# Optimization experiments

Measured on AMD Instinct MI355X. Metric: run time of the kernel, lower is better.

Reference implementation:

```python
"""Hybrid bidirectional encoder trunk (2 layers) applied to two request groups with shared weights.

Inputs:
  x_prompt (BATCH, SEQ, D_MODEL), x_sample (DEC_BATCH, DEC_SEQ, D_MODEL)
  c_prompt (BATCH, D_MODEL), c_sample (DEC_BATCH, D_MODEL)  per-sequence conditioning
  followed by the learned parameters (shared by both groups).
Outputs: (y_prompt (BATCH, SEQ, D_MODEL), y_sample (DEC_BATCH, DEC_SEQ, D_MODEL)).

Layer pattern: even layers = [differential attention | GQA with qk-RMSNorm + 2-D axial rotary]
as parallel head groups behind one combined input projection and one output projection;
odd layers = 2-D neighbourhood attention with learned relative position bias.
Every token mixer and every channel mixer (gated MLP with centred depthwise conv) is a
pre-RMSNorm sub-layer modulated by adaLN shift/scale/gate from c. Final RMSNorm.
"""
import math
import jax, jax.numpy as jnp
from jax import lax

D_MODEL = 1024
BATCH = 2
SEQ = 16384
DEPTH = 2
DEC_BATCH = 8
DEC_SEQ = 2048

GRID_W = 64
HEAD_DIM = 64
N_EVEN = (DEPTH + 1) // 2
N_ODD = DEPTH // 2
DIFF_HEADS = 4
DIFF_VDIM = 2 * HEAD_DIM
GQA_HEADS = 8
GQA_KV_HEADS = 2
GQA_GROUP = GQA_HEADS // GQA_KV_HEADS
NA_HEADS = D_MODEL // HEAD_DIM
NA_KH_MAX = 8
NA_KW = 16
NA_BLOCK = GRID_W
DIFF_QK_W = DIFF_HEADS * 2 * HEAD_DIM
DIFF_V_W = DIFF_HEADS * DIFF_VDIM
GQA_Q_W = GQA_HEADS * HEAD_DIM
GQA_KV_W = GQA_KV_HEADS * HEAD_DIM
EVEN_SPLITS = [DIFF_QK_W, 2 * DIFF_QK_W, 2 * DIFF_QK_W + DIFF_V_W,
               2 * DIFF_QK_W + DIFF_V_W + GQA_Q_W,
               2 * DIFF_QK_W + DIFF_V_W + GQA_Q_W + GQA_KV_W]
EVEN_IN_W = 2 * DIFF_QK_W + DIFF_V_W + GQA_Q_W + 2 * GQA_KV_W
MIX_W = DIFF_V_W + GQA_Q_W
NA_W = NA_HEADS * HEAD_DIM
D_FF = 2816
CONV_W = 3
Q_BLOCK = 128
ROPE_THETA = 10000.0
EPS = 1e-6
SUBLN_EPS = 1e-5


def rmsnorm(x, g, eps=EPS):
    xf = x.astype(jnp.float32)
    y = xf * lax.rsqrt(jnp.mean(xf * xf, axis=-1, keepdims=True) + eps)
    return (y * g.astype(jnp.float32)).astype(x.dtype)


def rope_1d(seq, dim):
    inv = ROPE_THETA ** (-jnp.arange(0, dim, 2, dtype=jnp.float32) / dim)
    t = jnp.arange(seq, dtype=jnp.float32)
    return t[:, None] * inv[None, :]


def rope_axial(seq, dim):
    half = dim // 2
    inv = ROPE_THETA ** (-jnp.arange(0, half, 2, dtype=jnp.float32) / half)
    t = jnp.arange(seq, dtype=jnp.int32)
    row = (t // GRID_W).astype(jnp.float32)
    col = (t % GRID_W).astype(jnp.float32)
    return jnp.concatenate([row[:, None] * inv[None, :], col[:, None] * inv[None, :]], axis=-1)


def apply_rope(x, ang):
    shape = (ang.shape[0],) + (1,) * (x.ndim - 3) + (ang.shape[1],)
    cos = jnp.cos(ang).reshape(shape).astype(x.dtype)
    sin = jnp.sin(ang).reshape(shape).astype(x.dtype)
    x1, x2 = jnp.split(x, 2, axis=-1)
    return jnp.concatenate([x1 * cos - x2 * sin, x2 * cos + x1 * sin], axis=-1)


def even_mixer(h, w_in, w_out, lam_vec, subln_g, qk_g, layer_idx):
    """Parallel head groups: differential attention (A) | GQA with axial rotary (B)."""
    b, s, _ = h.shape
    nb = s // Q_BLOCK
    proj = h @ w_in
    qa, ka, va, qb, kb, vb = jnp.split(proj, EVEN_SPLITS, axis=-1)
    ang1 = rope_1d(s, HEAD_DIM)
    qa = apply_rope(qa.reshape(b, s, DIFF_HEADS, 2, HEAD_DIM), ang1)
    ka = apply_rope(ka.reshape(b, s, DIFF_HEADS, 2, HEAD_DIM), ang1)
    va = va.reshape(b, s, DIFF_HEADS, DIFF_VDIM)
    lambda_init = 0.8 - 0.6 * math.exp(-0.3 * layer_idx)
    lf = lam_vec.astype(jnp.float32)
    lam = jnp.exp(jnp.sum(lf[0] * lf[1])) - jnp.exp(jnp.sum(lf[2] * lf[3])) + lambda_init
    ang2 = rope_axial(s, HEAD_DIM)
    qb = apply_rope(rmsnorm(qb.reshape(b, s, GQA_KV_HEADS, GQA_GROUP, HEAD_DIM), qk_g[0]), ang2)
    kb = apply_rope(rmsnorm(kb.reshape(b, s, GQA_KV_HEADS, HEAD_DIM), qk_g[1]), ang2)
    vb = vb.reshape(b, s, GQA_KV_HEADS, HEAD_DIM)
    scale = HEAD_DIM ** -0.5

    def block(qs):
        qa_b, qb_b = qs
        sa = jnp.einsum('bqhcd,bkhcd->bhcqk', qa_b, ka).astype(jnp.float32) * scale
        pa = jax.nn.softmax(sa, axis=-1)
        pdiff = pa[:, :, 0] - lam * pa[:, :, 1]
        oa = jnp.einsum('bhqk,bkhe->bqhe', pdiff.astype(va.dtype), va)
        oa = rmsnorm(oa, subln_g, eps=SUBLN_EPS) * (1.0 - lambda_init)
        sb = jnp.einsum('bqngd,bknd->bngqk', qb_b, kb).astype(jnp.float32) * scale
        pb = jax.nn.softmax(sb, axis=-1)
        ob = jnp.einsum('bngqk,bknd->bqngd', pb.astype(vb.dtype), vb)
        return jnp.concatenate([oa.reshape(b, Q_BLOCK, DIFF_V_W),
                                ob.reshape(b, Q_BLOCK, GQA_Q_W)], axis=-1)

    qa_blk = qa.reshape(b, nb, Q_BLOCK, DIFF_HEADS, 2, HEAD_DIM).swapaxes(0, 1)
    qb_blk = qb.reshape(b, nb, Q_BLOCK, GQA_KV_HEADS, GQA_GROUP, HEAD_DIM).swapaxes(0, 1)
    o = lax.map(block, (qa_blk, qb_blk))
    o = o.swapaxes(0, 1).reshape(b, s, MIX_W)
    return o @ w_out


def na_indices(s):
    """Per-query neighbour indices (s, kh*NA_KW) and relative-bias indices."""
    rows = s // GRID_W
    kh = min(NA_KH_MAX, rows)
    t = jnp.arange(s, dtype=jnp.int32)
    r = t // GRID_W
    col = t % GRID_W
    rs = jnp.clip(r - kh // 2, 0, rows - kh)
    cs = jnp.clip(col - NA_KW // 2, 0, GRID_W - NA_KW)
    kr = rs[:, None, None] + jnp.arange(kh, dtype=jnp.int32)[None, :, None]
    kc = cs[:, None, None] + jnp.arange(NA_KW, dtype=jnp.int32)[None, None, :]
    idx = (kr * GRID_W + kc).reshape(s, kh * NA_KW)
    dr = kr - r[:, None, None] + (NA_KH_MAX - 1)
    dc = kc - col[:, None, None] + (NA_KW - 1)
    bias_idx = (dr * (2 * NA_KW - 1) + dc).reshape(s, kh * NA_KW)
    return idx, bias_idx


def odd_mixer(h, w_qkv, rpb, w_out):
    """2-D neighbourhood attention with learned per-head relative position bias."""
    b, s, _ = h.shape
    nb = s // NA_BLOCK
    qkv = (h @ w_qkv).reshape(b, s, 3, NA_HEADS, HEAD_DIM)
    q, k, v = qkv[:, :, 0], qkv[:, :, 1], qkv[:, :, 2]
    idx, bias_idx = na_indices(s)
    n_keys = idx.shape[-1]
    rpb_flat = rpb.reshape(NA_HEADS, -1)
    scale = HEAD_DIM ** -0.5

    def block(xs):
        q_b, idx_b, bidx_b = xs
        kg = jnp.take(k, idx_b, axis=1)
        vg = jnp.take(v, idx_b, axis=1)
        bias = rpb_flat[:, bidx_b].astype(jnp.float32)
        sc = jnp.einsum('bqhd,bqkhd->bhqk', q_b, kg).astype(jnp.float32) * scale + bias[None]
        p = jax.nn.softmax(sc, axis=-1)
        o = jnp.einsum('bhqk,bqkhd->bqhd', p.astype(v.dtype), vg)
        return o.reshape(b, NA_BLOCK, NA_W)

    q_blk = q.reshape(b, nb, NA_BLOCK, NA_HEADS, HEAD_DIM).swapaxes(0, 1)
    o = lax.map(block, (q_blk, idx.reshape(nb, NA_BLOCK, n_keys),
                        bias_idx.reshape(nb, NA_BLOCK, n_keys)))
    o = o.swapaxes(0, 1).reshape(b, s, NA_W)
    return o @ w_out


def conv_ffn(h, w_up, conv_w, conv_b, w_down):
    """Gated MLP with centred depthwise conv (width 3) over positions after the up-projection."""
    u = h @ w_up
    up = jnp.pad(u, ((0, 0), (1, 1), (0, 0)))
    u = up[:, :-2] * conv_w[0] + up[:, 1:-1] * conv_w[1] + up[:, 2:] * conv_w[2] + conv_b
    gate, val = jnp.split(u, 2, axis=-1)
    return (jax.nn.silu(gate) * val) @ w_down


def trunk(x, c, ada_w, ada_b, norm_g, even_w_in, even_w_out, diff_lambda, diff_subln_g,
          gqa_qk_g, odd_w_qkv, odd_rpb, odd_w_out, ffn_w_up, ffn_conv_w, ffn_conv_b,
          ffn_w_down, final_g):
    c_act = jax.nn.silu(c)
    for l in range(DEPTH):
        mod = c_act @ ada_w[l] + ada_b[l]
        sh1, sc1, g1, sh2, sc2, g2 = [m[:, None, :] for m in jnp.split(mod, 6, axis=-1)]
        h = rmsnorm(x, norm_g[l, 0]) * (1.0 + sc1) + sh1
        if l % 2 == 0:
            e = l // 2
            m = even_mixer(h, even_w_in[e], even_w_out[e], diff_lambda[e], diff_subln_g[e],
                           gqa_qk_g[e], l)
        else:
            o = l // 2
            m = odd_mixer(h, odd_w_qkv[o], odd_rpb[o], odd_w_out[o])
        x = x + g1 * m
        h = rmsnorm(x, norm_g[l, 1]) * (1.0 + sc2) + sh2
        x = x + g2 * conv_ffn(h, ffn_w_up[l], ffn_conv_w[l], ffn_conv_b[l], ffn_w_down[l])
    return rmsnorm(x, final_g)


def setup_inputs(seed: int = 0) -> dict:
    key = jax.random.key(seed)
    ks = jax.random.split(key, 20)
    D = D_MODEL

    def nrm(k, shape, scale):
        return jax.random.normal(k, shape, jnp.float32) * scale

    return {
        "x_prompt": nrm(ks[0], (BATCH, SEQ, D), 1.0),
        "x_sample": nrm(ks[1], (DEC_BATCH, DEC_SEQ, D), 1.0),
        "c_prompt": nrm(ks[2], (BATCH, D), 1.0),
        "c_sample": nrm(ks[3], (DEC_BATCH, D), 1.0),
        "ada_w": nrm(ks[4], (DEPTH, D, 6 * D), D ** -0.5),
        "ada_b": nrm(ks[5], (DEPTH, 6 * D), 0.02),
        "norm_g": 1.0 + nrm(ks[6], (DEPTH, 2, D), 0.02),
        "even_w_in": nrm(ks[7], (N_EVEN, D, EVEN_IN_W), D ** -0.5),
        "even_w_out": nrm(ks[8], (N_EVEN, MIX_W, D), MIX_W ** -0.5),
        "diff_lambda": nrm(ks[9], (N_EVEN, 4, HEAD_DIM), 0.1),
        "diff_subln_g": 1.0 + nrm(ks[10], (N_EVEN, DIFF_VDIM), 0.02),
        "gqa_qk_g": 1.0 + nrm(ks[11], (N_EVEN, 2, HEAD_DIM), 0.02),
        "odd_w_qkv": nrm(ks[12], (N_ODD, D, 3 * NA_W), D ** -0.5),
        "odd_rpb": nrm(ks[13], (N_ODD, NA_HEADS, 2 * NA_KH_MAX - 1, 2 * NA_KW - 1), 0.5),
        "odd_w_out": nrm(ks[14], (N_ODD, NA_W, D), NA_W ** -0.5),
        "ffn_w_up": nrm(ks[15], (DEPTH, D, 2 * D_FF), D ** -0.5),
        "ffn_conv_w": nrm(ks[16], (DEPTH, CONV_W, 2 * D_FF), CONV_W ** -0.5),
        "ffn_conv_b": nrm(ks[17], (DEPTH, 2 * D_FF), 0.02),
        "ffn_w_down": nrm(ks[18], (DEPTH, D_FF, D), D_FF ** -0.5),
        "final_g": 1.0 + nrm(ks[19], (D,), 0.02),
    }


def reference(x_prompt, x_sample, c_prompt, c_sample, ada_w, ada_b, norm_g, even_w_in,
              even_w_out, diff_lambda, diff_subln_g, gqa_qk_g, odd_w_qkv, odd_rpb, odd_w_out,
              ffn_w_up, ffn_conv_w, ffn_conv_b, ffn_w_down, final_g):
    y_prompt = trunk(x_prompt, c_prompt, ada_w, ada_b, norm_g, even_w_in, even_w_out,
                     diff_lambda, diff_subln_g, gqa_qk_g, odd_w_qkv, odd_rpb, odd_w_out,
                     ffn_w_up, ffn_conv_w, ffn_conv_b, ffn_w_down, final_g)
    y_sample = trunk(x_sample, c_sample, ada_w, ada_b, norm_g, even_w_in, even_w_out,
                     diff_lambda, diff_subln_g, gqa_qk_g, odd_w_qkv, odd_rpb, odd_w_out,
                     ffn_w_up, ffn_conv_w, ffn_conv_b, ffn_w_down, final_g)
    return (y_prompt, y_sample)
```

## Files before the change

### kernel.hip

```cpp
#include <hip/hip_runtime.h>
#include <hip/hip_cooperative_groups.h>
#include <cstdio>
namespace cg = cooperative_groups;

typedef unsigned short u16;
typedef __attribute__((ext_vector_type(8))) short bf16x8;
typedef __attribute__((ext_vector_type(16))) float f32x16;
typedef __attribute__((ext_vector_type(4))) unsigned u32x4;
typedef __attribute__((ext_vector_type(2))) unsigned u32x2;
typedef __attribute__((ext_vector_type(2))) float f32x2;
typedef __attribute__((ext_vector_type(2))) __bf16 bf16v2;

#define DI __device__ __forceinline__
#define MFMA(a, b, c) __builtin_amdgcn_mfma_f32_32x32x16_bf16((a), (b), (c), 0, 0, 0)

#ifndef ONE_LAUNCH
#define ONE_LAUNCH 1
#endif

constexpr int NTHR = 512;
constexpr int DM = 1024;
constexpr int NTOK = 49152;
constexpr int NTOK_P = 32768;
constexpr int SP = 16384, SS = 2048;
constexpr int DFF = 2816;
constexpr int QK0_LD = 1664;
constexpr int QK1_LD = 2048;
constexpr int NPHASE = 16;

constexpr size_t OFF_WT_IN = 0;
constexpr size_t OFF_WT_OUT0 = OFF_WT_IN + (size_t)2304 * 1024 * 2;
constexpr size_t OFF_WT_UP0 = OFF_WT_OUT0 + (size_t)1024 * 1024 * 2;
constexpr size_t OFF_WT_UP1 = OFF_WT_UP0 + (size_t)5632 * 1024 * 2;
constexpr size_t OFF_WT_DN0 = OFF_WT_UP1 + (size_t)5632 * 1024 * 2;
constexpr size_t OFF_WT_DN1 = OFF_WT_DN0 + (size_t)1024 * 2816 * 2;
constexpr size_t OFF_WT_QKV = OFF_WT_DN1 + (size_t)1024 * 2816 * 2;
constexpr size_t OFF_WT_OUT1 = OFF_WT_QKV + (size_t)3072 * 1024 * 2;
constexpr size_t OFF_MOD = OFF_WT_OUT1 + (size_t)1024 * 1024 * 2;
constexpr size_t OFF_CS1 = OFF_MOD + (size_t)2 * 10 * 6144 * 4;
constexpr size_t OFF_CS2 = OFF_CS1 + (size_t)16384 * 32 * 8;
constexpr size_t OFF_H = OFF_CS2 + (size_t)16384 * 32 * 8;
constexpr size_t OFF_BIG = OFF_H + (size_t)NTOK * 1024 * 2;
constexpr size_t BIG_BYTES = (size_t)NTOK * 3072 * 2;
constexpr size_t OFF_VT0 = OFF_BIG + (size_t)NTOK * QK0_LD * 2;
constexpr size_t OFF_VT1 = OFF_BIG + (size_t)NTOK * QK1_LD * 2;
constexpr size_t OFF_STASH = OFF_BIG + BIG_BYTES;
constexpr size_t STASH_PER_BLOCK = (size_t)8 * 64 * 64 * 4;
constexpr size_t OFF_BAR = OFF_STASH + 256 * STASH_PER_BLOCK;
constexpr size_t OFF_ZERO = OFF_BAR + 4096;
constexpr size_t WS_NEEDED = OFF_ZERO + 256;

constexpr int LDS_BYTES = 133120;
constexpr float QK_SCALE_LOG2 = 0.125f * 1.4426950408889634f;

__device__ const float INV1[32] = {1.000000000e+00f, 7.498942614e-01f, 5.623413324e-01f, 4.216965139e-01f, 3.162277639e-01f, 2.371373773e-01f, 1.778279394e-01f, 1.333521307e-01f, 1.000000015e-01f, 7.498941571e-02f, 5.623413250e-02f, 4.216965288e-02f, 3.162277490e-02f, 2.371373773e-02f, 1.778279431e-02f, 1.333521493e-02f, 9.999999776e-03f, 7.498941850e-03f, 5.623413250e-03f, 4.216964822e-03f, 3.162277630e-03f, 2.371373586e-03f, 1.778279431e-03f, 1.333521446e-03f, 1.000000047e-03f, 7.498942432e-04f, 5.623413017e-04f, 4.216965172e-04f, 3.162277571e-04f, 2.371373703e-04f, 1.778279402e-04f, 1.333521504e-04f};
__device__ const float INV2[16] = {1.000000000e+00f, 5.623413324e-01f, 3.162277639e-01f, 1.778279394e-01f, 1.000000015e-01f, 5.623413250e-02f, 3.162277490e-02f, 1.778279431e-02f, 9.999999776e-03f, 5.623413250e-03f, 3.162277630e-03f, 1.778279431e-03f, 1.000000047e-03f, 5.623413017e-04f, 3.162277571e-04f, 1.778279402e-04f};

struct Params {
  const float *x_prompt, *x_sample, *c_prompt, *c_sample, *ada_w, *ada_b, *norm_g, *even_w_in, *even_w_out,
      *diff_lambda, *diff_subln_g, *gqa_qk_g, *odd_w_qkv, *odd_rpb, *odd_w_out, *ffn_w_up, *ffn_conv_w,
      *ffn_conv_b, *ffn_w_down, *final_g;
  float* out;
  char* ws;
};

DI unsigned pk_bf16(float a, float b) {
  f32x2 v = {a, b};
  bf16v2 r = __builtin_convertvector(v, bf16v2);
  return __builtin_bit_cast(unsigned, r);
}
DI u16 to_bf16(float a) { return (u16)(pk_bf16(a, 0.f) & 0xffffu); }
DI float bf16_to_f(u16 v) { return __uint_as_float(((unsigned)v) << 16); }
DI void half_swap(u32x2& X, u32x2& Y) {
  typedef __attribute__((ext_vector_type(2))) unsigned u2_;
  const u2_ a = __builtin_amdgcn_permlane32_swap(X.x, Y.x, false, false);
  const u2_ b = __builtin_amdgcn_permlane32_swap(X.y, Y.y, false, false);
  X.x = a.x; Y.x = a.y; X.y = b.x; Y.y = b.y;
}
DI int opaque_tid() { int t = threadIdx.x; asm volatile("" : "+v"(t)); return t; }
DI float fexp2(float x) { return __builtin_amdgcn_exp2f(x); }
DI int swz(int row, int chunk) { return row * 128 + ((chunk ^ ((row >> 1) & 7)) << 4); }
DI int crow(int i, int h) { return (i & 3) + 8 * (i >> 2) + 4 * h; }
DI void seq_of_token(int t, int& bb, int& tokbase, int& S) {
  if (t < NTOK_P) { bb = t >> 14; tokbase = bb << 14; S = SP; }
  else { int u = (t - NTOK_P) >> 11; bb = 2 + u; tokbase = NTOK_P + (u << 11); S = SS; }
}
DI const float* xin_row(const Params& p, int t) {
  return (t < NTOK_P) ? (p.x_prompt + (size_t)t * DM) : (p.x_sample + (size_t)(t - NTOK_P) * DM);
}
DI int logical_index(int it) {
  const int G = gridDim.x, b = blockIdx.x;
  if ((G & 7) == 0) return it * G + (b & 7) * (G >> 3) + (b >> 3);
  return it * G + b;
}

DI void phase0_item(const Params& p, int item, char* lds) {
  const int tid = opaque_tid();
  if (item < 192) {
    const int l = item / 96, jc = item % 96;
    float* cact = (float*)lds;
    float* red = (float*)(lds + 40960);
    for (int e = tid; e < 10240; e += NTHR) {
      int bb = e >> 10, k = e & 1023;
      float c = (bb < 2) ? p.c_prompt[bb * 1024 + k] : p.c_sample[(bb - 2) * 1024 + k];
      cact[e] = c / (1.f + __expf(-c));
    }
    __syncthreads();
    const int col = tid & 63, kg = tid >> 6;
    float acc[10];
#pragma unroll
    for (int b = 0; b < 10; ++b) acc[b] = 0.f;
    const float* w = p.ada_w + (size_t)l * 1024 * 6144 + (size_t)(kg * 128) * 6144 + jc * 64 + col;
#pragma unroll 8
    for (int k = 0; k < 128; ++k) {
      float wv = w[(size_t)k * 6144];
#pragma unroll
      for (int b = 0; b < 10; ++b) acc[b] += cact[b * 1024 + kg * 128 + k] * wv;
    }
#pragma unroll
    for (int b = 0; b < 10; ++b) red[(kg * 10 + b) * 64 + col] = acc[b];
    __syncthreads();
    for (int e = tid; e < 640; e += NTHR) {
      int b = e >> 6, c = e & 63;
      float s = p.ada_b[l * 6144 + jc * 64 + c];
#pragma unroll
      for (int g = 0; g < 8; ++g) s += red[(g * 10 + b) * 64 + c];
      ((float*)(p.ws + OFF_MOD))[(l * 10 + b) * 6144 + jc * 64 + c] = s;
    }
    __syncthreads();
    return;
  }
  item -= 192;
  if (item < 6080) {
    const float* src; u16* dst; int K, N, perm = 0, tl;
    if (item < 576) { src = p.even_w_in; dst = (u16*)(p.ws + OFF_WT_IN); K = 1024; N = 2304; tl = item; }
    else if (item < 832) { src = p.even_w_out; dst = (u16*)(p.ws + OFF_WT_OUT0); K = 1024; N = 1024; tl = item - 576; }
    else if (item < 2240) { src = p.ffn_w_up; dst = (u16*)(p.ws + OFF_WT_UP0); K = 1024; N = 5632; perm = 1; tl = item - 832; }
    else if (item < 3648) { src = p.ffn_w_up + (size_t)1024 * 5632; dst = (u16*)(p.ws + OFF_WT_UP1); K = 1024; N = 5632; perm = 1; tl = item - 2240; }
    else if (item < 4352) { src = p.ffn_w_down; dst = (u16*)(p.ws + OFF_WT_DN0); K = 2816; N = 1024; tl = item - 3648; }
    else if (item < 5056) { src = p.ffn_w_down + (size_t)2816 * 1024; dst = (u16*)(p.ws + OFF_WT_DN1); K = 2816; N = 1024; tl = item - 4352; }
    else if (item < 5824) { src = p.odd_w_qkv; dst = (u16*)(p.ws + OFF_WT_QKV); K = 1024; N = 3072; tl = item - 5056; }
    else { src = p.odd_w_out; dst = (u16*)(p.ws + OFF_WT_OUT1); K = 1024; N = 1024; tl = item - 5824; }
    const int ntn = N >> 6;
    const int k0 = (tl / ntn) << 6, n0 = (tl % ntn) << 6;
    float* T = (float*)lds;
    const int a = tid >> 6, c = tid & 63;
#pragma unroll
    for (int i = 0; i < 8; ++i) {
      int kk = a + 8 * i;
      T[kk * 65 + c] = src[(size_t)(k0 + kk) * N + n0 + c];
    }
    __syncthreads();
#pragma unroll
    for (int i = 0; i < 8; ++i) {
      int nn = a + 8 * i;
      int n = n0 + nn;
      int row = n;
      if (perm) {
        if (n < DFF) row = ((n >> 7) << 8) + (n & 127);
        else { int n2 = n - DFF; row = ((n2 >> 7) << 8) + 128 + (n2 & 127); }
      }
      dst[(size_t)row * K + k0 + c] = to_bf16(T[c * 65 + nn]);
    }
    __syncthreads();
    return;
  }
  item -= 6080;
  {
#pragma unroll
    for (int i = 0; i < 8; ++i) {
      int e = item * 4096 + i * 512 + tid;
      int tab = e >> 19;
      int ee = e & 524287;
      int t = ee >> 5, j = ee & 31;
      float ang;
      if (tab == 0) ang = (float)t * INV1[j];
      else ang = (j < 16) ? (float)(t >> 6) * INV2[j] : (float)(t & 63) * INV2[j - 16];
      double rev = (double)ang * 0.15915494309189533577;
      double fr = rev - rint(rev);
      float f = (float)fr;
      f32x2 cs = {__builtin_amdgcn_cosf(f), __builtin_amdgcn_sinf(f)};
      ((f32x2*)(p.ws + (tab ? OFF_CS2 : OFF_CS1)))[ee] = cs;
    }
  }
}

DI void phase_ln(const Params& p, int layer, int sub, bool first, bool final_, const u16* M, int glayer, int goff) {
  const int tid = opaque_tid(), lane = tid & 63, w = tid >> 6;
  const float* gn = final_ ? p.final_g : (p.norm_g + (layer * 2 + sub) * 1024);
  const float* mod = (const float*)(p.ws + OFF_MOD);
  u16* H = (u16*)(p.ws + OFF_H);
  const int nw = gridDim.x * 8, gw = blockIdx.x * 8 + w;
  const int rows_per = (NTOK + nw - 1) / nw;
  const int r0 = gw * rows_per;
  const int r1 = (r0 + rows_per < NTOK) ? (r0 + rows_per) : NTOK;
  if (r0 >= r1) return;
  auto load_row = [&](int row, float4 (&v)[4], u32x2 (&mm)[4]) {
    const float* xr = first ? xin_row(p, row) : (p.out + (size_t)row * DM);
#pragma unroll
    for (int j = 0; j < 4; ++j) v[j] = *(const float4*)(xr + j * 256 + lane * 4);
    if (M) {
#pragma unroll
      for (int j = 0; j < 4; ++j) mm[j] = *(const u32x2*)(M + (size_t)row * DM + j * 256 + lane * 4);
    }
  };
  float4 pg[4], psh[4], pgm[4];
  int cur_bb = -1;
  float4 v[4], vn[4], vn2[4];
  u32x2 mm[4], mmn[4], mmn2[4];
#pragma unroll
  for (int j = 0; j < 4; ++j) {
    mm[j] = (u32x2){0u, 0u}; mmn[j] = (u32x2){0u, 0u}; mmn2[j] = (u32x2){0u, 0u};
    vn[j] = (float4){0.f, 0.f, 0.f, 0.f}; vn2[j] = (float4){0.f, 0.f, 0.f, 0.f};
  }
  load_row(r0, v, mm);
  if (r0 + 1 < r1) load_row(r0 + 1, vn, mmn);
  for (int row = r0; row < r1; ++row) {
    if (row + 2 < r1) load_row(row + 2, vn2, mmn2);
    int bb, tokbase, S;
    seq_of_token(row, bb, tokbase, S);
    if (bb != cur_bb) {
      cur_bb = bb;
      const float* mrow = mod + (layer * 10 + bb) * 6144 + sub * 3072;
      const float* grow = mod + (glayer * 10 + bb) * 6144 + goff;
#pragma unroll
      for (int j = 0; j < 4; ++j) {
        const int c = j * 256 + lane * 4;
        const float4 g = *(const float4*)(gn + c);
        if (final_) { pg[j] = g; psh[j] = (float4){0.f, 0.f, 0.f, 0.f}; }
        else {
          const float4 sh = *(const float4*)(mrow + c);
          const float4 sc = *(const float4*)(mrow + 1024 + c);
          pg[j] = (float4){g.x * (1.f + sc.x), g.y * (1.f + sc.y), g.z * (1.f + sc.z), g.w * (1.f + sc.w)};
          psh[j] = sh;
        }
        if (M) pgm[j] = *(const float4*)(grow + c);
      }
    }
    if (M) {
#pragma unroll
      for (int j = 0; j < 4; ++j) {
        const int c = j * 256 + lane * 4;
        v[j].x += pgm[j].x * __uint_as_float(mm[j].x << 16);
        v[j].y += pgm[j].y * __uint_as_float(mm[j].x & 0xffff0000u);
        v[j].z += pgm[j].z * __uint_as_float(mm[j].y << 16);
        v[j].w += pgm[j].w * __uint_as_float(mm[j].y & 0xffff0000u);
        if (!final_) *(float4*)(p.out + (size_t)row * DM + c) = v[j];
      }
    }
    float ss = 0.f;
#pragma unroll
    for (int j = 0; j < 4; ++j) ss += v[j].x * v[j].x + v[j].y * v[j].y + v[j].z * v[j].z + v[j].w * v[j].w;
#pragma unroll
    for (int o = 1; o < 64; o <<= 1) ss += __shfl_xor(ss, o);
    const float rstd = rsqrtf(ss * (1.f / 1024.f) + 1e-6f);
    if (final_) {
#pragma unroll
      for (int j = 0; j < 4; ++j) {
        float4 o4 = {v[j].x * rstd * pg[j].x, v[j].y * rstd * pg[j].y, v[j].z * rstd * pg[j].z, v[j].w * rstd * pg[j].w};
        *(float4*)(p.out + (size_t)row * DM + j * 256 + lane * 4) = o4;
      }
    } else {
#pragma unroll
      for (int j = 0; j < 4; ++j) {
        const int c = j * 256 + lane * 4;
        const float a0 = v[j].x * rstd * pg[j].x + psh[j].x;
        const float a1 = v[j].y * rstd * pg[j].y + psh[j].y;
        const float a2 = v[j].z * rstd * pg[j].z + psh[j].z;
        const float a3 = v[j].w * rstd * pg[j].w + psh[j].w;
        u32x2 o2 = {pk_bf16(a0, a1), pk_bf16(a2, a3)};
        *(u32x2*)(H + (size_t)row * DM + c) = o2;
      }
    }
#pragma unroll
    for (int j = 0; j < 4; ++j) { v[j] = vn[j]; mm[j] = mmn[j]; vn[j] = vn2[j]; mmn[j] = mmn2[j]; }
  }
}

template <bool SWAP>
DI void gemm_mainloop(f32x16 (&acc)[4][2], const u16* __restrict__ A, int lda, int rlo, int rhi,
                      const u16* __restrict__ B, int ldb, int K, char* lds, const u16* zero_line) {
  const int tid = opaque_tid(), lane = tid & 63, w = tid >> 6;
  const int wm = w >> 2, wn = w & 3;
  const int h = lane >> 5, r = lane & 31;
  const int lr = tid >> 3, lc = tid & 7;
#pragma unroll
  for (int mi = 0; mi < 4; ++mi)
#pragma unroll
    for (int ni = 0; ni < 2; ++ni)
#pragma unroll
      for (int i = 0; i < 16; ++i) acc[mi][ni][i] = 0.f;
  const int gch = (lc ^ ((lr >> 1) & 7)) * 8;
  const u16* ap = A + (ptrdiff_t)lr * lda + gch;
  const u16* bp = B + (ptrdiff_t)lr * ldb + gch;
  const int nk = K >> 6;
  typedef __attribute__((address_space(3))) unsigned lds_u32;
  auto glds = [&](int kt, int st) {
    char* as_ = lds + st * 65536 + tid * 16;
#pragma unroll
    for (int i = 0; i < 4; ++i) {
      const int rr = lr + 64 * i;
      const u16* srca = (rr >= rlo && rr < rhi) ? (ap + (ptrdiff_t)(64 * i) * lda + kt * 64) : (zero_line + lc * 8);
      __builtin_amdgcn_global_load_lds((const unsigned*)srca, (lds_u32*)(as_ + i * 8192), 16, 0, 0);
      __builtin_amdgcn_global_load_lds((const unsigned*)(bp + (ptrdiff_t)(64 * i) * ldb + kt * 64), (lds_u32*)(as_ + 32768 + i * 8192), 16, 0, 0);
    }
  };
  const int sw = (r >> 1) & 7;
  const int arow_off = (wm * 128 + r) * 128;
  const int brow_off = 32768 + (wn * 64 + r) * 128;
  __syncthreads();
  glds(0, 0);
  asm volatile("s_waitcnt vmcnt(0)" ::: "memory");
  __syncthreads();
  bf16x8 fa[2][4], fb[2][2];
#pragma unroll
// ... 247 lines not shown
          for (int ni = 0; ni < 2; ++ni)
#pragma unroll
            for (int j = 0; j < 4; ++j) {
              u32x2 v = {pk_bf16(acc[mi][ni][4 * j], acc[mi][ni][4 * j + 1]), pk_bf16(acc[mi][ni][4 * j + 2], acc[mi][ni][4 * j + 3])};
              *(u32x2*)(wbase + mi * 32 * RS + (ni * 32 + 8 * j) * 2) = v;
            }
      }
      __syncthreads();
      {
        const int q4 = tid & 31, seg = tid >> 5;
        const int ch = nt * 128 + 4 * q4;
        const float* cw = p.ffn_conv_w + (size_t)ga.layer * 3 * 5632;
        const float* cb = p.ffn_conv_b + (size_t)ga.layer * 5632;
        float4 wg[3], wv[3];
#pragma unroll
        for (int t3 = 0; t3 < 3; ++t3) { wg[t3] = *(const float4*)(cw + t3 * 5632 + ch); wv[t3] = *(const float4*)(cw + t3 * 5632 + DFF + ch); }
        const float4 bg = *(const float4*)(cb + ch);
        const float4 bv = *(const float4*)(cb + DFF + ch);
        const char* gbase = lds + q4 * 8;
        const char* vbase = lds + 256 + q4 * 8;
        const int R0 = 1 + seg * 16;
        const int Rend = (R0 + 16 < 255) ? (R0 + 16) : 255;
        auto ld4 = [&](const char* b_, int R) -> float4 {
          const u32x2 u = *(const u32x2*)(b_ + R * RS);
          float4 f = {__uint_as_float(u.x << 16), __uint_as_float(u.x & 0xffff0000u), __uint_as_float(u.y << 16), __uint_as_float(u.y & 0xffff0000u)};
          return f;
        };
        float4 pg = ld4(gbase, R0 - 1), pvv = ld4(vbase, R0 - 1);
        float4 cg_ = ld4(gbase, R0), cv_ = ld4(vbase, R0);
        u16* Aout = (u16*)(p.ws + OFF_BIG) + (ptrdiff_t)(tokbase + pos0) * DFF + ch;
#pragma unroll 4
        for (int R = R0; R < Rend; ++R) {
          const float4 ng = ld4(gbase, R + 1), nv = ld4(vbase, R + 1);
          if (pos0 + R < S) {
            const int tflat = pos0 + R;
            const int ps = (tflat < NTOK_P) ? (tflat & (SP - 1)) : ((tflat - NTOK_P) & (SS - 1));
            const int Ss = (tflat < NTOK_P) ? SP : SS;
            const float mp = (ps == 0) ? 0.f : 1.f;
            const float mn = (ps == Ss - 1) ? 0.f : 1.f;
            float g[4], v[4];
            g[0] = mp * pg.x * wg[0].x + cg_.x * wg[1].x + mn * ng.x * wg[2].x + bg.x;
            g[1] = mp * pg.y * wg[0].y + cg_.y * wg[1].y + mn * ng.y * wg[2].y + bg.y;
            g[2] = mp * pg.z * wg[0].z + cg_.z * wg[1].z + mn * ng.z * wg[2].z + bg.z;
            g[3] = mp * pg.w * wg[0].w + cg_.w * wg[1].w + mn * ng.w * wg[2].w + bg.w;
            v[0] = mp * pvv.x * wv[0].x + cv_.x * wv[1].x + mn * nv.x * wv[2].x + bv.x;
            v[1] = mp * pvv.y * wv[0].y + cv_.y * wv[1].y + mn * nv.y * wv[2].y + bv.y;
            v[2] = mp * pvv.z * wv[0].z + cv_.z * wv[1].z + mn * nv.z * wv[2].z + bv.z;
            v[3] = mp * pvv.w * wv[0].w + cv_.w * wv[1].w + mn * nv.w * wv[2].w + bv.w;
            float a_[4];
#pragma unroll
            for (int e = 0; e < 4; ++e) a_[e] = g[e] * __builtin_amdgcn_rcpf(1.f + fexp2(-1.4426950408889634f * g[e])) * v[e];
            u32x2 ov = {pk_bf16(a_[0], a_[1]), pk_bf16(a_[2], a_[3])};
            *(u32x2*)(Aout + (ptrdiff_t)R * DFF) = ov;
          }
          pg = cg_; pvv = cv_; cg_ = ng; cv_ = nv;
        }
      }
    }
  }
}

constexpr int ATT_STAGE = 24576;
template <int DV, bool NA>
DI void flash_pass(f32x16 (&o)[DV / 32], const u16* __restrict__ Qp, const u16* __restrict__ Kb, int ldk,
                   const u16* __restrict__ Vt, int S, int tile0, int ntiles, char* lds, float cscale,
                   int wlo, int whi, const float* bias_lds, int r_w, int qc) {
  const int tid = opaque_tid(), lane = tid & 63;
  const int h = lane >> 5, r = lane & 31;
  bf16x8 q[4];
#pragma unroll
  for (int ks = 0; ks < 4; ++ks) q[ks] = *(const bf16x8*)(Qp + ks * 16 + h * 8);
#pragma unroll
  for (int mv = 0; mv < DV / 32; ++mv)
#pragma unroll
    for (int i = 0; i < 16; ++i) o[mv][i] = 0.f;
  float m_run = -INFINITY, l_run = 0.f;
  const int lr = tid >> 3, lc = tid & 7;
  const int wsw = lr * 128 + ((lc ^ ((lr >> 1) & 7)) << 4);
  u32x4 rk, rv[DV / 64];
  auto gload = [&](int ti) {
    const size_t key0 = (size_t)(tile0 + ti) * 64;
    rk = *(const u32x4*)(Kb + (key0 + lr) * ldk + lc * 8);
#pragma unroll
    for (int i = 0; i < DV / 64; ++i) rv[i] = *(const u32x4*)(Vt + (size_t)(lr + 64 * i) * S + key0 + lc * 8);
  };
  auto swrite = [&](int st) {
    char* ks_ = lds + st * ATT_STAGE;
    *(u32x4*)(ks_ + wsw) = rk;
#pragma unroll
    for (int i = 0; i < DV / 64; ++i) *(u32x4*)(ks_ + 8192 + i * 8192 + wsw) = rv[i];
  };
  const int pr = (r & 0x13) | ((r & 4) << 1) | ((r & 8) >> 1);
  const int ksw = (pr >> 1) & 7;
  const int vsw = (r >> 1) & 7;
  const int cs_ = NA ? min(max(qc - 8, 0), 48) : 0;
  __syncthreads();
  gload(0);
  swrite(0);
  if (ntiles > 1) gload(1);
  __syncthreads();
  for (int ti = 0; ti < ntiles; ++ti) {
    if (ti + 1 < ntiles) {
      swrite((ti + 1) & 1);
      if (ti + 2 < ntiles) gload(ti + 2);
    }
    const char* st = lds + (ti & 1) * ATT_STAGE;
    const bool active = !NA || ((tile0 + ti) >= wlo && (tile0 + ti) <= whi);
    if (active) {
      f32x16 s0, s1;
#pragma unroll
      for (int i = 0; i < 16; ++i) { s0[i] = 0.f; s1[i] = 0.f; }
      {
        bf16x8 ka[4], kb_[4];
#pragma unroll
        for (int ks = 0; ks < 4; ++ks) {
          const int co = ((2 * ks + h) ^ ksw) << 4;
          ka[ks] = *(const bf16x8*)(st + pr * 128 + co);
          kb_[ks] = *(const bf16x8*)(st + (32 + pr) * 128 + co);
        }
        asm volatile("" ::: "memory");
#pragma unroll
        for (int ks = 0; ks < 4; ++ks) {
          s0 = MFMA(ka[ks], q[ks], s0);
          s1 = MFMA(kb_[ks], q[ks], s1);
        }
      }
      bf16x8 vf0[2][DV / 32];
#pragma unroll
      for (int c2 = 0; c2 < 2; ++c2) {
        const int co = ((2 * c2 + h) ^ vsw) << 4;
#pragma unroll
        for (int mv = 0; mv < DV / 32; ++mv) vf0[c2][mv] = *(const bf16x8*)(st + 8192 + (mv * 32 + r) * 128 + co);
      }
      asm volatile("" ::: "memory");
      float t[32];
#pragma unroll
      for (int i = 0; i < 16; ++i) { t[i] = s0[i]; t[16 + i] = s1[i]; }
      if (NA) {
        const int kr = tile0 + ti;
        const int brow = (kr - r_w + 7) * 31;
#pragma unroll
        for (int e = 0; e < 32; ++e) {
          const int i = e & 15, j = i >> 2;
          const int kc = (e >> 4) * 32 + 16 * (j >> 1) + 8 * h + 4 * (j & 1) + (i & 3);
          const bool valid = (kc >= cs_) && (kc < cs_ + 16);
          const int bi = valid ? (brow + kc - qc + 15) : 0;
          const float bv = bias_lds[bi];
          t[e] = valid ? (t[e] + bv) : -INFINITY;
        }
      }
      float mx = t[0];
#pragma unroll
      for (int e = 1; e < 32; ++e) mx = fmaxf(mx, t[e]);
      {
        typedef __attribute__((ext_vector_type(2))) unsigned u2x_;
        const unsigned mu_ = __float_as_uint(mx);
        const u2x_ sw_ = __builtin_amdgcn_permlane32_swap(mu_, mu_, false, false);
        mx = fmaxf(__uint_as_float(sw_.x), __uint_as_float(sw_.y));
      }
      if (__builtin_amdgcn_ballot_w64(mx > m_run + 8.f) != 0ull) {
        const float m_new = fmaxf(m_run, mx);
        const float alpha = fexp2(m_run - m_new);
        l_run *= alpha;
        m_run = m_new;
#pragma unroll
        for (int mv = 0; mv < DV / 32; ++mv)
#pragma unroll
          for (int i = 0; i < 16; ++i) o[mv][i] *= alpha;
      }
      float ls = 0.f;
#pragma unroll
      for (int e = 0; e < 32; ++e) { t[e] = fexp2(t[e] - m_run); ls += t[e]; }
      l_run += ls;
      bf16x8 pf[2][2];
#pragma unroll
      for (int kb = 0; kb < 2; ++kb)
#pragma unroll
        for (int c2 = 0; c2 < 2; ++c2) {
          const int e0 = kb * 16 + c2 * 8;
          u32x4 pw = {pk_bf16(t[e0], t[e0 + 1]), pk_bf16(t[e0 + 2], t[e0 + 3]), pk_bf16(t[e0 + 4], t[e0 + 5]), pk_bf16(t[e0 + 6], t[e0 + 7])};
          pf[kb][c2] = __builtin_bit_cast(bf16x8, pw);
        }
      bf16x8 vf1[2][DV / 32];
#pragma unroll
      for (int c2 = 0; c2 < 2; ++c2) {
        const int co = ((4 + 2 * c2 + h) ^ vsw) << 4;
#pragma unroll
        for (int mv = 0; mv < DV / 32; ++mv) vf1[c2][mv] = *(const bf16x8*)(st + 8192 + (mv * 32 + r) * 128 + co);
      }
      asm volatile("" ::: "memory");
#pragma unroll
      for (int c2 = 0; c2 < 2; ++c2)
#pragma unroll
        for (int mv = 0; mv < DV / 32; ++mv) o[mv] = MFMA(vf0[c2][mv], pf[0][c2], o[mv]);
#pragma unroll
      for (int c2 = 0; c2 < 2; ++c2)
#pragma unroll
        for (int mv = 0; mv < DV / 32; ++mv) o[mv] = MFMA(vf1[c2][mv], pf[1][c2], o[mv]);
    }
    __syncthreads();
  }
  const float lt = l_run + __shfl_xor(l_run, 32);
  const float inv = 1.f / lt;
#pragma unroll
  for (int mv = 0; mv < DV / 32; ++mv)
#pragma unroll
    for (int i = 0; i < 16; ++i) o[mv][i] *= inv;
}


DI void flash_pass_q2(f32x16 (&o)[2][2], const u16* __restrict__ Qp0, const u16* __restrict__ Qp1,
                      const u16* __restrict__ Kb, int ldk, const u16* __restrict__ Vt, int S, int ntiles, char* lds) {
  const int tid = opaque_tid(), lane = tid & 63;
  const int h = lane >> 5, r = lane & 31;
  bf16x8 q[2][4];
#pragma unroll
  for (int ks = 0; ks < 4; ++ks) {
    q[0][ks] = *(const bf16x8*)(Qp0 + ks * 16 + h * 8);
    q[1][ks] = *(const bf16x8*)(Qp1 + ks * 16 + h * 8);
  }
#pragma unroll
  for (int hq = 0; hq < 2; ++hq)
#pragma unroll
    for (int mv = 0; mv < 2; ++mv)
#pragma unroll
      for (int i = 0; i < 16; ++i) o[hq][mv][i] = 0.f;
  float m_run[2] = {-INFINITY, -INFINITY}, l_run[2] = {0.f, 0.f};
  const int lr = tid >> 3, lc = tid & 7;
  const int wsw = lr * 128 + ((lc ^ ((lr >> 1) & 7)) << 4);
  u32x4 rk, rv;
  auto gload = [&](int ti) {
    const size_t key0 = (size_t)ti * 64;
    rk = *(const u32x4*)(Kb + (key0 + lr) * ldk + lc * 8);
    rv = *(const u32x4*)(Vt + (size_t)lr * S + key0 + lc * 8);
  };
  auto swrite = [&](int st) {
    char* ks_ = lds + st * ATT_STAGE;
    *(u32x4*)(ks_ + wsw) = rk;
    *(u32x4*)(ks_ + 8192 + wsw) = rv;
  };
  const int pr = (r & 0x13) | ((r & 4) << 1) | ((r & 8) >> 1);
  const int ksw = (pr >> 1) & 7;
  const int vsw = (r >> 1) & 7;
  __syncthreads();
  gload(0);
  swrite(0);
  if (ntiles > 1) gload(1);
  __syncthreads();
  for (int ti = 0; ti < ntiles; ++ti) {
    if (ti + 1 < ntiles) {
      swrite((ti + 1) & 1);
      if (ti + 2 < ntiles) gload(ti + 2);
    }
    const char* st = lds + (ti & 1) * ATT_STAGE;
    f32x16 s[2][2];
#pragma unroll
    for (int hq = 0; hq < 2; ++hq)
#pragma unroll
      for (int kb = 0; kb < 2; ++kb)
#pragma unroll
        for (int i = 0; i < 16; ++i) s[hq][kb][i] = 0.f;
    {
      bf16x8 ka[4], kb_[4];
#pragma unroll
      for (int ks = 0; ks < 4; ++ks) {
        const int co = ((2 * ks + h) ^ ksw) << 4;
        ka[ks] = *(const bf16x8*)(st + pr * 128 + co);
        kb_[ks] = *(const bf16x8*)(st + (32 + pr) * 128 + co);
      }
      asm volatile("" ::: "memory");
#pragma unroll
      for (int ks = 0; ks < 4; ++ks) {
        s[0][0] = MFMA(ka[ks], q[0][ks], s[0][0]);
        s[0][1] = MFMA(kb_[ks], q[0][ks], s[0][1]);
        s[1][0] = MFMA(ka[ks], q[1][ks], s[1][0]);
        s[1][1] = MFMA(kb_[ks], q[1][ks], s[1][1]);
      }
    }
    bf16x8 pf[2][2][2];
#pragma unroll
    for (int hq = 0; hq < 2; ++hq) {
      float t[32];
#pragma unroll
      for (int i = 0; i < 16; ++i) { t[i] = s[hq][0][i]; t[16 + i] = s[hq][1][i]; }
      float mx = t[0];
#pragma unroll
      for (int e = 1; e < 32; ++e) mx = fmaxf(mx, t[e]);
      {
        typedef __attribute__((ext_vector_type(2))) unsigned u2x_;
        const unsigned mu_ = __float_as_uint(mx);
        const u2x_ sw_ = __builtin_amdgcn_permlane32_swap(mu_, mu_, false, false);
        mx = fmaxf(__uint_as_float(sw_.x), __uint_as_float(sw_.y));
      }
      if (__builtin_amdgcn_ballot_w64(mx > m_run[hq] + 8.f) != 0ull) {
        const float m_new = fmaxf(m_run[hq], mx);
        const float alpha = fexp2(m_run[hq] - m_new);
        l_run[hq] *= alpha;
        m_run[hq] = m_new;
#pragma unroll
        for (int mv = 0; mv < 2; ++mv)
#pragma unroll
          for (int i = 0; i < 16; ++i) o[hq][mv][i] *= alpha;
      }
      float ls = 0.f;
#pragma unroll
      for (int e = 0; e < 32; ++e) { t[e] = fexp2(t[e] - m_run[hq]); ls += t[e]; }
      l_run[hq] += ls;
#pragma unroll
      for (int kb = 0; kb < 2; ++kb)
#pragma unroll
        for (int c2 = 0; c2 < 2; ++c2) {
          const int e0 = kb * 16 + c2 * 8;
          u32x4 pw = {pk_bf16(t[e0], t[e0 + 1]), pk_bf16(t[e0 + 2], t[e0 + 3]), pk_bf16(t[e0 + 4], t[e0 + 5]), pk_bf16(t[e0 + 6], t[e0 + 7])};
          pf[hq][kb][c2] = __builtin_bit_cast(bf16x8, pw);
        }
    }
    bf16x8 vf[2][2][2];
#pragma unroll
    for (int kb = 0; kb < 2; ++kb)
#pragma unroll
      for (int c2 = 0; c2 < 2; ++c2) {
        const int co = ((4 * kb + 2 * c2 + h) ^ vsw) << 4;
#pragma unroll
        for (int mv = 0; mv < 2; ++mv) vf[kb][c2][mv] = *(const bf16x8*)(st + 8192 + (mv * 32 + r) * 128 + co);
      }
    asm volatile("" ::: "memory");
#pragma unroll
    for (int kb = 0; kb < 2; ++kb)
#pragma unroll
      for (int c2 = 0; c2 < 2; ++c2)
#pragma unroll
        for (int mv = 0; mv < 2; ++mv) {
          o[0][mv] = MFMA(vf[kb][c2][mv], pf[0][kb][c2], o[0][mv]);
          o[1][mv] = MFMA(vf[kb][c2][mv], pf[1][kb][c2], o[1][mv]);
        }
    __syncthreads();
  }
#pragma unroll
  for (int hq = 0; hq < 2; ++hq) {
    const float lt = l_run[hq] + __shfl_xor(l_run[hq], 32);
    const float inv = 1.f / lt;
#pragma unroll
    for (int mv = 0; mv < 2; ++mv)
#pragma unroll
      for (int i = 0; i < 16; ++i) o[hq][mv][i] *= inv;
  }
}

DI void flash_pass_na(f32x16 (&o)[2], const u16* __restrict__ Qp, const u16* __restrict__ Kb, int ldk,
                      const u16* __restrict__ Vt, int S, int tile0, int ntiles, char* lds, int wlo, int whi,
                      const float* bias_lds, int qrow, int rs_q, int qcol, int cs0) {
  const int tid = opaque_tid(), lane = tid & 63;
  const int h = lane >> 5, r = lane & 31;
  bf16x8 q[4];
#pragma unroll
  for (int ks = 0; ks < 4; ++ks) q[ks] = *(const bf16x8*)(Qp + ks * 16 + h * 8);
#pragma unroll
  for (int mv = 0; mv < 2; ++mv)
#pragma unroll
    for (int i = 0; i < 16; ++i) o[mv][i] = 0.f;
  float m_run = -1e30f, l_run = 0.f;
  const int lr = tid >> 3, lc = tid & 7;
  const int wsw = lr * 128 + ((lc ^ ((lr >> 1) & 7)) << 4);
  u32x4 rk, rv;
  auto gload = [&](int ti) {
    const size_t key0 = (size_t)(tile0 + ti) * 64;
    rk = *(const u32x4*)(Kb + (key0 + lr) * ldk + lc * 8);
    rv = *(const u32x4*)(Vt + (size_t)lr * S + key0 + lc * 8);
  };
  auto swrite = [&](int st) {
    char* ks_ = lds + st * ATT_STAGE;
    *(u32x4*)(ks_ + wsw) = rk;
    *(u32x4*)(ks_ + 8192 + wsw) = rv;
  };
  const int pr = (r & 0x13) | ((r & 4) << 1) | ((r & 8) >> 1);
  const int krow = cs0 + pr;
  const int ksw = (krow >> 1) & 7;
  const int vsw = (r >> 1) & 7;
  const int vch0 = cs0 >> 3;
  const int csq = min(max(qcol - 8, 0), 48);
  bool navalid[16];
#pragma unroll
  for (int i = 0; i < 16; ++i) {
    const int j = i >> 2;
    const int kc = cs0 + 16 * (j >> 1) + 8 * h + 4 * (j & 1) + (i & 3);
    navalid[i] = (unsigned)(kc - csq) < 16u;
  }
  const int dcb = cs0 + 8 * h - qcol + 15;
  __syncthreads();
  gload(0);
  swrite(0);
  if (ntiles > 1) gload(1);
  __syncthreads();
  for (int ti = 0; ti < ntiles; ++ti) {
    if (ti + 1 < ntiles) {
      swrite((ti + 1) & 1);
      if (ti + 2 < ntiles) gload(ti + 2);
    }
    const char* st = lds + (ti & 1) * ATT_STAGE;
    const int kr = tile0 + ti;
    if (kr >= wlo && kr <= whi) {
      f32x16 s0;
#pragma unroll
      for (int i = 0; i < 16; ++i) s0[i] = 0.f;
      {
        bf16x8 ka[4];
#pragma unroll
        for (int ks = 0; ks < 4; ++ks) ka[ks] = *(const bf16x8*)(st + krow * 128 + (((2 * ks + h) ^ ksw) << 4));
        asm volatile("" ::: "memory");
#pragma unroll
        for (int ks = 0; ks < 4; ++ks) s0 = MFMA(ka[ks], q[ks], s0);
      }
      bf16x8 vf[2][2];
#pragma unroll
      for (int c2 = 0; c2 < 2; ++c2) {
        const int co = ((vch0 + 2 * c2 + h) ^ vsw) << 4;
#pragma unroll
        for (int mv = 0; mv < 2; ++mv) vf[c2][mv] = *(const bf16x8*)(st + 8192 + (mv * 32 + r) * 128 + co);
      }
      asm volatile("" ::: "memory");
      const bool rowok = (kr >= rs_q) && (kr <= rs_q + 7);
      const int bidx = rowok ? ((kr - qrow + 7) * 31 + dcb) : 64;
      float t[16];
#pragma unroll
      for (int i = 0; i < 16; ++i) {
        const int j = i >> 2;
        const int kco = 16 * (j >> 1) + 4 * (j & 1) + (i & 3);
        const bool ok = navalid[i] && rowok;
        const float bv = bias_lds[ok ? (bidx + kco) : 0];
        t[i] = ok ? (s0[i] + bv) : -INFINITY;
      }
      float mx = t[0];
#pragma unroll
      for (int e = 1; e < 16; ++e) mx = fmaxf(mx, t[e]);
      {
        typedef __attribute__((ext_vector_type(2))) unsigned u2x_;
        const unsigned mu_ = __float_as_uint(mx);
        const u2x_ sw_ = __builtin_amdgcn_permlane32_swap(mu_, mu_, false, false);
        mx = fmaxf(__uint_as_float(sw_.x), __uint_as_float(sw_.y));
      }
      if (__builtin_amdgcn_ballot_w64(mx > m_run + 8.f) != 0ull) {
        const float m_new = fmaxf(m_run, mx);
        const float alpha = fexp2(m_run - m_new);
        l_run *= alpha;
        m_run = m_new;
#pragma unroll
        for (int mv = 0; mv < 2; ++mv)
#pragma unroll
          for (int i = 0; i < 16; ++i) o[mv][i] *= alpha;
      }
      float ls = 0.f;
#pragma unroll
      for (int e = 0; e < 16; ++e) { t[e] = fexp2(t[e] - m_run); ls += t[e]; }
      l_run += ls;
#pragma unroll
      for (int c2 = 0; c2 < 2; ++c2) {
        const int e0 = c2 * 8;
        u32x4 pw = {pk_bf16(t[e0], t[e0 + 1]), pk_bf16(t[e0 + 2], t[e0 + 3]), pk_bf16(t[e0 + 4], t[e0 + 5]), pk_bf16(t[e0 + 6], t[e0 + 7])};
        const bf16x8 pf = __builtin_bit_cast(bf16x8, pw);
#pragma unroll
        for (int mv = 0; mv < 2; ++mv) o[mv] = MFMA(vf[c2][mv], pf, o[mv]);
      }
    }
    __syncthreads();
  }
  const float lt = l_run + __shfl_xor(l_run, 32);
  const float inv = 1.f / lt;
#pragma unroll
  for (int mv = 0; mv < 2; ++mv)
#pragma unroll
    for (int i = 0; i < 16; ++i) o[mv][i] *= inv;
}

DI void phase_attn0(const Params& p, char* lds) {
  const int tid = opaque_tid(), lane = tid & 63, w = tid >> 6;
  const int h = lane >> 5, r = lane & 31;
  const u16* QK = (const u16*)(p.ws + OFF_BIG);
  const u16* VT = (const u16*)(p.ws + OFF_VT0);
  u16* O = (u16*)(p.ws + OFF_H);
  float* stash = (float*)(p.ws + OFF_STASH) + (((size_t)blockIdx.x * 8 + w) * 64 + lane) * 64;
  float lam;
  {
    const float* lf = p.diff_lambda;
    float a = lf[lane] * lf[64 + lane];
    float b = lf[128 + lane] * lf[192 + lane];
#pragma unroll
    for (int o_ = 1; o_ < 64; o_ <<= 1) { a += __shfl_xor(a, o_); b += __shfl_xor(b, o_); }
    lam = __expf(a) - __expf(b) + 0.2f;
  }
  const int total = 1536;
  const int G = gridDim.x;
  const bool dyn = ((G & 7) == 0);
  unsigned* qhead = (unsigned*)(p.ws + OFF_BAR + 256 * (1 + (blockIdx.x & 7)));
  volatile int* qslot = (volatile int*)(lds + 2 * ATT_STAGE + 4096);
  for (int it0 = 0;; ++it0) {
    int lt;
    if (dyn) {
      __syncthreads();
      if (tid == 0) *qslot = (int)__hip_atomic_fetch_add(qhead, 1u, __ATOMIC_RELAXED, __HIP_MEMORY_SCOPE_AGENT);
      __syncthreads();
      const int k = *qslot;
      const int per = G >> 3;
      const int it = k / per;
      if (it * G >= total) break;
      lt = it * G + (blockIdx.x & 7) * per + (k - it * per);
    } else {
      if (it0 * G >= total) break;
      lt = it0 * G + blockIdx.x;
    }
    if (lt >= total) continue;
    int cls, bb, head, qb, S, tokbase;
    if (lt < 512) { cls = 0; bb = lt >> 8; head = (lt >> 6) & 3; qb = lt & 63; }
    else if (lt < 1024) { int u = lt - 512; cls = 1; bb = u >> 8; head = (u >> 6) & 3; qb = u & 63; }
    else if (lt < 1280) { int u = lt - 1024; cls = 0; bb = 2 + (u >> 5); head = (u >> 3) & 3; qb = u & 7; }
    else { int u = lt - 1280; cls = 1; bb = 2 + (u >> 5); head = (u >> 3) & 3; qb = u & 7; }
    if (bb < 2) { S = SP; tokbase = bb * SP; } else { S = SS; tokbase = NTOK_P + (bb - 2) * SS; }
    const int tq = tokbase + qb * 256 + w * 32 + r;
    const u16* Kseq = QK + (size_t)tokbase * QK0_LD;
    const u16* Vseq = VT + (size_t)640 * tokbase;
    if (cls == 0) {
      f32x16 o[4];
#pragma unroll 1
      for (int comp = 0; comp < 2; ++comp) {
        const int hc = head * 2 + comp;
        flash_pass<128, false>(o, QK + (size_t)tq * QK0_LD + hc * 64, Kseq + 512 + hc * 64, QK0_LD,
                               Vseq + (size_t)(head * 128) * S, S, 0, S >> 6, lds, QK_SCALE_LOG2, 0, 0, nullptr, 0, 0);
        if (comp == 0) {
#pragma unroll
          for (int mv = 0; mv < 4; ++mv) {
#pragma unroll
            for (int i = 0; i < 4; ++i) {
              float4 v4 = {o[mv][4 * i], o[mv][4 * i + 1], o[mv][4 * i + 2], o[mv][4 * i + 3]};
              *(float4*)(stash + mv * 16 + i * 4) = v4;
            }
            asm volatile("" ::: "memory");
          }
        }
      }
      float ss = 0.f;
#pragma unroll
      for (int mv = 0; mv < 4; ++mv) {
#pragma unroll
        for (int i = 0; i < 4; ++i) {
          const float4 s4 = *(const float4*)(stash + mv * 16 + i * 4);
          float v;
          v = s4.x - lam * o[mv][4 * i]; o[mv][4 * i] = v; ss += v * v;
          v = s4.y - lam * o[mv][4 * i + 1]; o[mv][4 * i + 1] = v; ss += v * v;
          v = s4.z - lam * o[mv][4 * i + 2]; o[mv][4 * i + 2] = v; ss += v * v;
          v = s4.w - lam * o[mv][4 * i + 3]; o[mv][4 * i + 3] = v; ss += v * v;
        }
        asm volatile("" ::: "memory");
      }
      ss += __shfl_xor(ss, 32);
      const float rs = rsqrtf(ss * (1.f / 128.f) + 1e-5f) * 0.8f;
      u16* orow = O + (size_t)tq * DM + head * 128;
#pragma unroll
      for (int mv = 0; mv < 4; ++mv) {
#pragma unroll
        for (int jp = 0; jp < 2; ++jp) {
          u32x2 XY[2];
#pragma unroll
          for (int jj = 0; jj < 2; ++jj) {
            const int j = 2 * jp + jj;
            const float4 g = *(const float4*)(p.diff_subln_g + mv * 32 + 8 * j + 4 * h);
            XY[jj] = (u32x2){pk_bf16(o[mv][4 * j] * rs * g.x, o[mv][4 * j + 1] * rs * g.y),
                             pk_bf16(o[mv][4 * j + 2] * rs * g.z, o[mv][4 * j + 3] * rs * g.w)};
          }
          half_swap(XY[0], XY[1]);
          u32x4 v = {XY[0].x, XY[0].y, XY[1].x, XY[1].y};
          *(u32x4*)(orow + mv * 32 + 16 * jp + 8 * h) = v;
        }
        asm volatile("" ::: "memory");
      }
    } else {
      f32x16 o[2][2];
      const int kvh = head >> 1;
      const u16* qrow = QK + (size_t)tq * QK0_LD + 1024 + (2 * head) * 64;
      flash_pass_q2(o, qrow, qrow + 64, Kseq + 1536 + kvh * 64, QK0_LD, Vseq + (size_t)(512 + kvh * 64) * S, S, S >> 6, lds);
#pragma unroll
      for (int hq = 0; hq < 2; ++hq) {
        u16* orow = O + (size_t)tq * DM + 512 + (2 * head + hq) * 64;
#pragma unroll
        for (int mv = 0; mv < 2; ++mv)
#pragma unroll
          for (int jp = 0; jp < 2; ++jp) {
            u32x2 X = {pk_bf16(o[hq][mv][8 * jp], o[hq][mv][8 * jp + 1]), pk_bf16(o[hq][mv][8 * jp + 2], o[hq][mv][8 * jp + 3])};
            u32x2 Y = {pk_bf16(o[hq][mv][8 * jp + 4], o[hq][mv][8 * jp + 5]), pk_bf16(o[hq][mv][8 * jp + 6], o[hq][mv][8 * jp + 7])};
            half_swap(X, Y);
            u32x4 v = {X.x, X.y, Y.x, Y.y};
            *(u32x4*)(orow + mv * 32 + 16 * jp + 8 * h) = v;
          }
      }
    }
// ... 144 lines not shown
```

Baseline: 7.418 ms.

## Vectorise phase-0 weight loads and replace permlane32 swap with shuffle

```diff
diff --git a/kernel.hip b/kernel.hip
--- a/kernel.hip
+++ b/kernel.hip
@@ -106,26 +106,29 @@
       cact[e] = c / (1.f + __expf(-c));
     }
     __syncthreads();
-    const int col = tid & 63, kg = tid >> 6;
-    float acc[10];
-#pragma unroll
-    for (int b = 0; b < 10; ++b) acc[b] = 0.f;
-    const float* w = p.ada_w + (size_t)l * 1024 * 6144 + (size_t)(kg * 128) * 6144 + jc * 64 + col;
+    const int c4 = tid & 15, kg = tid >> 4;
+    float4 acc[10];
+#pragma unroll
+    for (int b = 0; b < 10; ++b) acc[b] = (float4){0.f, 0.f, 0.f, 0.f};
+    const float* w = p.ada_w + (size_t)l * 1024 * 6144 + (size_t)(kg * 32) * 6144 + jc * 64 + c4 * 4;
 #pragma unroll 8
-    for (int k = 0; k < 128; ++k) {
-      float wv = w[(size_t)k * 6144];
-#pragma unroll
-      for (int b = 0; b < 10; ++b) acc[b] += cact[b * 1024 + kg * 128 + k] * wv;
-    }
-#pragma unroll
-    for (int b = 0; b < 10; ++b) red[(kg * 10 + b) * 64 + col] = acc[b];
+    for (int k = 0; k < 32; ++k) {
+      const float4 wv = *(const float4*)(w + (size_t)k * 6144);
+#pragma unroll
+      for (int b = 0; b < 10; ++b) {
+        const float cv = cact[b * 1024 + kg * 32 + k];
+        acc[b].x += cv * wv.x; acc[b].y += cv * wv.y; acc[b].z += cv * wv.z; acc[b].w += cv * wv.w;
+      }
+    }
+#pragma unroll
+    for (int b = 0; b < 10; ++b) *(float4*)(red + (kg * 10 + b) * 64 + c4 * 4) = acc[b];
     __syncthreads();
     for (int e = tid; e < 640; e += NTHR) {
       int b = e >> 6, c = e & 63;
-      float s = p.ada_b[l * 6144 + jc * 64 + c];
-#pragma unroll
-      for (int g = 0; g < 8; ++g) s += red[(g * 10 + b) * 64 + c];
-      ((float*)(p.ws + OFF_MOD))[(l * 10 + b) * 6144 + jc * 64 + c] = s;
+      float s_ = p.ada_b[l * 6144 + jc * 64 + c];
+#pragma unroll 8
+      for (int g = 0; g < 32; ++g) s_ += red[(g * 10 + b) * 64 + c];
+      ((float*)(p.ws + OFF_MOD))[(l * 10 + b) * 6144 + jc * 64 + c] = s_;
     }
     __syncthreads();
     return;
@@ -144,23 +147,27 @@
     const int ntn = N >> 6;
     const int k0 = (tl / ntn) << 6, n0 = (tl % ntn) << 6;
     float* T = (float*)lds;
-    const int a = tid >> 6, c = tid & 63;
-#pragma unroll
-    for (int i = 0; i < 8; ++i) {
-      int kk = a + 8 * i;
-      T[kk * 65 + c] = src[(size_t)(k0 + kk) * N + n0 + c];
+    {
+      const int kk = tid >> 4, n4 = tid & 15;
+#pragma unroll
+      for (int i = 0; i < 2; ++i) {
+        const float4 v = *(const float4*)(src + (size_t)(k0 + kk + 32 * i) * N + n0 + 4 * n4);
+        float* tr = T + (kk + 32 * i) * 65 + 4 * n4;
+        tr[0] = v.x; tr[1] = v.y; tr[2] = v.z; tr[3] = v.w;
+      }
     }
     __syncthreads();
-#pragma unroll
-    for (int i = 0; i < 8; ++i) {
-      int nn = a + 8 * i;
-      int n = n0 + nn;
+    {
+      const int nn = tid >> 3, k8 = tid & 7;
+      const int n = n0 + nn;
       int row = n;
       if (perm) {
         if (n < DFF) row = ((n >> 7) << 8) + (n & 127);
         else { int n2 = n - DFF; row = ((n2 >> 7) << 8) + 128 + (n2 & 127); }
       }
-      dst[(size_t)row * K + k0 + c] = to_bf16(T[c * 65 + nn]);
+      const float* tc = T + (8 * k8) * 65 + nn;
+      u32x4 o4 = {pk_bf16(tc[0], tc[65]), pk_bf16(tc[130], tc[195]), pk_bf16(tc[260], tc[325]), pk_bf16(tc[390], tc[455])};
+      *(u32x4*)(dst + (size_t)row * K + k0 + 8 * k8) = o4;
     }
     __syncthreads();
     return;
@@ -714,12 +721,7 @@
       float mx = t[0];
 #pragma unroll
       for (int e = 1; e < 32; ++e) mx = fmaxf(mx, t[e]);
-      {
-        typedef __attribute__((ext_vector_type(2))) unsigned u2x_;
-        const unsigned mu_ = __float_as_uint(mx);
-        const u2x_ sw_ = __builtin_amdgcn_permlane32_swap(mu_, mu_, false, false);
-        mx = fmaxf(__uint_as_float(sw_.x), __uint_as_float(sw_.y));
-      }
+      mx = fmaxf(mx, __shfl_xor(mx, 32));
       if (__builtin_amdgcn_ballot_w64(mx > m_run + 8.f) != 0ull) {
         const float m_new = fmaxf(m_run, mx);
         const float alpha = fexp2(m_run - m_new);
@@ -848,12 +850,7 @@
       float mx = t[0];
 #pragma unroll
       for (int e = 1; e < 32; ++e) mx = fmaxf(mx, t[e]);
-      {
-        typedef __attribute__((ext_vector_type(2))) unsigned u2x_;
-        const unsigned mu_ = __float_as_uint(mx);
-        const u2x_ sw_ = __builtin_amdgcn_permlane32_swap(mu_, mu_, false, false);
-        mx = fmaxf(__uint_as_float(sw_.x), __uint_as_float(sw_.y));
-      }
+      mx = fmaxf(mx, __shfl_xor(mx, 32));
       if (__builtin_amdgcn_ballot_w64(mx > m_run[hq] + 8.f) != 0ull) {
         const float m_new = fmaxf(m_run[hq], mx);
         const float alpha = fexp2(m_run[hq] - m_new);
@@ -995,12 +992,7 @@
       float mx = t[0];
 #pragma unroll
       for (int e = 1; e < 16; ++e) mx = fmaxf(mx, t[e]);
-      {
-        typedef __attribute__((ext_vector_type(2))) unsigned u2x_;
-        const unsigned mu_ = __float_as_uint(mx);
-        const u2x_ sw_ = __builtin_amdgcn_permlane32_swap(mu_, mu_, false, false);
-        mx = fmaxf(__uint_as_float(sw_.x), __uint_as_float(sw_.y));
-      }
+      mx = fmaxf(mx, __shfl_xor(mx, 32));
       if (__builtin_amdgcn_ballot_w64(mx > m_run + 8.f) != 0ull) {
         const float m_new = fmaxf(m_run, mx);
         const float alpha = fexp2(m_run - m_new);
```

Result: no change. 7.335 ms (-1.1%).
